# Kernel tuning notes

Measured on AMD Instinct MI355X. Metric: run time of the kernel, lower is better.

The kernel has to match this reference:

```python
"""Hybrid autoregressive decoder trunk: 4 layers of a macaron hybrid block.

Even layers: token mixing by two parallel head groups sharing ONE combined input
projection and ONE output projection:
  A) multi-head latent attention (low-rank q / kv compression, decoupled rotary key),
  B) chunked causal spatial-gating MLP (gMLP SGU over 128-position chunks).
Odd layers: short gated depthwise convolution mixer (LFM2 style).
Every layer: x += 0.5*FFN_pre(norm x); x += Mixer(norm x); x += 0.5*FFN_post(norm x).
Final RMSNorm.

Inputs:  x (BATCH, SEQ, D_MODEL) float32, positions (BATCH, SEQ) int32, weights.
Output:  (BATCH, SEQ, D_MODEL).
"""
import jax, jax.numpy as jnp
from jax import lax

D_MODEL = 1024
BATCH = 1
SEQ = 16384
DEPTH = 4

MLA_HEADS = 8
QK_NOPE_DIM = 64
QK_ROPE_DIM = 32
V_HEAD_DIM = 64
Q_LORA_RANK = 384
KV_LORA_RANK = 256
ROPE_THETA = 10000.0
Q_BLOCK = 128
SG_GROUPS = 8
SG_GROUP_DIM = 64
SG_WIDTH = SG_GROUPS * SG_GROUP_DIM
SG_CHUNK = 128
CONV_WIDTH = D_MODEL
CONV_K = 3
D_FF = 2816
NORM_EPS = 1e-6

MLA_OUT = MLA_HEADS * V_HEAD_DIM
MIX_WIDTH = MLA_OUT + SG_WIDTH
QK_HEAD_DIM = QK_NOPE_DIM + QK_ROPE_DIM
EVEN_IN = Q_LORA_RANK + KV_LORA_RANK + QK_ROPE_DIM + 2 * SG_WIDTH
N_EVEN = (DEPTH + 1) // 2
N_ODD = DEPTH // 2


def rms_norm(x, g):
    x32 = x.astype(jnp.float32)
    y = x32 * lax.rsqrt(jnp.mean(x32 * x32, axis=-1, keepdims=True) + NORM_EPS)
    return (y * g.astype(jnp.float32)).astype(x.dtype)


def swiglu(h, w_gate, w_up, w_down):
    return (jax.nn.silu(h @ w_gate) * (h @ w_up)) @ w_down


def rope_tables(positions):
    inv_freq = ROPE_THETA ** (-jnp.arange(0, QK_ROPE_DIM, 2, dtype=jnp.float32) / QK_ROPE_DIM)
    ang = positions.astype(jnp.float32)[..., None] * inv_freq
    return jnp.cos(ang), jnp.sin(ang)


def apply_rope(t, cos, sin):
    t32 = t.astype(jnp.float32)
    t1, t2 = jnp.split(t32, 2, axis=-1)
    out = jnp.concatenate([t1 * cos - t2 * sin, t1 * sin + t2 * cos], axis=-1)
    return out.astype(t.dtype)


def mla_attention(q_nope, q_rope, k_nope, k_rope, v):
    B, S, H, _ = q_nope.shape
    nb = S // Q_BLOCK
    scale = QK_HEAD_DIM ** -0.5
    k_idx = jnp.arange(S)

    def to_blocks(t):
        return jnp.moveaxis(t.reshape(B, nb, Q_BLOCK, *t.shape[2:]), 1, 0)

    def one_block(args):
        qn, qr, i = args
        s = (jnp.einsum('bqhd,bkhd->bhqk', qn, k_nope, preferred_element_type=jnp.float32)
             + jnp.einsum('bqhr,bkr->bhqk', qr, k_rope, preferred_element_type=jnp.float32)) * scale
        q_idx = i * Q_BLOCK + jnp.arange(Q_BLOCK)
        s = jnp.where(k_idx[None, :] <= q_idx[:, None], s, -jnp.inf)
        p = jax.nn.softmax(s, axis=-1).astype(v.dtype)
        return jnp.einsum('bhqk,bkhd->bqhd', p, v)

    out = lax.map(one_block, (to_blocks(q_nope), to_blocks(q_rope), jnp.arange(nb)))
    return jnp.moveaxis(out, 0, 1).reshape(B, S, H * V_HEAD_DIM)


def spatial_gating(z, sg_norm, sg_w, sg_b):
    u, v = jnp.split(z, 2, axis=-1)
    v = rms_norm(v, sg_norm)
    B, S, _ = v.shape
    nc = S // SG_CHUNK
    v = v.reshape(B, nc, SG_CHUNK, SG_GROUPS, SG_GROUP_DIM)
    w = sg_w * jnp.tril(jnp.ones((SG_CHUNK, SG_CHUNK), dtype=sg_w.dtype))
    mixed = jnp.einsum('gts,bnsgc->bntgc', w, v) + sg_b.T[None, None, :, :, None]
    return u * mixed.reshape(B, S, SG_WIDTH)


def mla_sgu_mixer(h, cos, sin, w_in, q_norm, w_uq, kv_norm, w_ukv, sg_norm, sg_w, sg_b, w_out):
    B, S, _ = h.shape
    proj = h @ w_in
    c_q, c_kv, k_rope, z = jnp.split(
        proj, [Q_LORA_RANK, Q_LORA_RANK + KV_LORA_RANK, Q_LORA_RANK + KV_LORA_RANK + QK_ROPE_DIM], axis=-1)
    q = (rms_norm(c_q, q_norm) @ w_uq).reshape(B, S, MLA_HEADS, QK_HEAD_DIM)
    q_nope = q[..., :QK_NOPE_DIM]
    q_rope = apply_rope(q[..., QK_NOPE_DIM:], cos[:, :, None, :], sin[:, :, None, :])
    k_rope = apply_rope(k_rope, cos, sin)
    kv = (rms_norm(c_kv, kv_norm) @ w_ukv).reshape(B, S, MLA_HEADS, QK_NOPE_DIM + V_HEAD_DIM)
    k_nope, v = kv[..., :QK_NOPE_DIM], kv[..., QK_NOPE_DIM:]
    attn = mla_attention(q_nope, q_rope, k_nope, k_rope, v)
    sg = spatial_gating(jax.nn.gelu(z, approximate=False), sg_norm, sg_w, sg_b)
    return jnp.concatenate([attn, sg], axis=-1) @ w_out


def short_conv_mixer(h, w_in, conv_w, w_out):
    b_gate, c_gate, z = jnp.split(h @ w_in, 3, axis=-1)
    y = lax.conv_general_dilated(
        c_gate * z, conv_w[:, None, :], window_strides=(1,), padding=[(CONV_K - 1, 0)],
        dimension_numbers=('NWC', 'WIO', 'NWC'), feature_group_count=CONV_WIDTH)
    return (b_gate * y) @ w_out


def setup_inputs(seed: int = 0) -> dict:
    key = jax.random.key(seed)
    keys = iter(jax.random.split(key, 32))
    f32 = jnp.float32

    def dense(shape, fan_in):
        return jax.random.normal(next(keys), shape, f32) * (fan_in ** -0.5)

    def gain(shape):
        return 1.0 + 0.1 * jax.random.normal(next(keys), shape, f32)

    x = jax.random.normal(next(keys), (BATCH, SEQ, D_MODEL), f32)
    offset = jax.random.randint(next(keys), (BATCH, 1), 0, 1024, dtype=jnp.int32)
    positions = offset + jnp.arange(SEQ, dtype=jnp.int32)[None, :]
    return {
        "x": x,
        "positions": positions,
        "ffn_pre_norm": gain((DEPTH, D_MODEL)),
        "ffn_pre_w_gate": dense((DEPTH, D_MODEL, D_FF), D_MODEL),
        "ffn_pre_w_up": dense((DEPTH, D_MODEL, D_FF), D_MODEL),
        "ffn_pre_w_down": dense((DEPTH, D_FF, D_MODEL), D_FF),
        "mix_norm": gain((DEPTH, D_MODEL)),
        "ffn_post_norm": gain((DEPTH, D_MODEL)),
        "ffn_post_w_gate": dense((DEPTH, D_MODEL, D_FF), D_MODEL),
        "ffn_post_w_up": dense((DEPTH, D_MODEL, D_FF), D_MODEL),
        "ffn_post_w_down": dense((DEPTH, D_FF, D_MODEL), D_FF),
        "even_w_in": dense((N_EVEN, D_MODEL, EVEN_IN), D_MODEL),
        "q_norm": gain((N_EVEN, Q_LORA_RANK)),
        "w_uq": dense((N_EVEN, Q_LORA_RANK, MLA_HEADS * QK_HEAD_DIM), Q_LORA_RANK),
        "kv_norm": gain((N_EVEN, KV_LORA_RANK)),
        "w_ukv": dense((N_EVEN, KV_LORA_RANK, MLA_HEADS * (QK_NOPE_DIM + V_HEAD_DIM)), KV_LORA_RANK),
        "sg_norm": gain((N_EVEN, SG_WIDTH)),
        "sg_w": dense((N_EVEN, SG_GROUPS, SG_CHUNK, SG_CHUNK), SG_CHUNK),
        "sg_b": gain((N_EVEN, SG_GROUPS, SG_CHUNK)),
        "even_w_out": dense((N_EVEN, MIX_WIDTH, D_MODEL), MIX_WIDTH),
        "conv_w_in": dense((N_ODD, D_MODEL, 3 * CONV_WIDTH), D_MODEL),
        "conv_w": dense((N_ODD, CONV_K, CONV_WIDTH), CONV_K),
        "conv_w_out": dense((N_ODD, CONV_WIDTH, D_MODEL), CONV_WIDTH),
        "final_norm": gain((D_MODEL,)),
    }


def reference(x, positions, ffn_pre_norm, ffn_pre_w_gate, ffn_pre_w_up, ffn_pre_w_down,
              mix_norm, ffn_post_norm, ffn_post_w_gate, ffn_post_w_up, ffn_post_w_down,
              even_w_in, q_norm, w_uq, kv_norm, w_ukv, sg_norm, sg_w, sg_b, even_w_out,
              conv_w_in, conv_w, conv_w_out, final_norm):
    cos, sin = rope_tables(positions)
    for layer in range(DEPTH):
        x = x + 0.5 * swiglu(rms_norm(x, ffn_pre_norm[layer]),
                             ffn_pre_w_gate[layer], ffn_pre_w_up[layer], ffn_pre_w_down[layer])
        h = rms_norm(x, mix_norm[layer])
        if layer % 2 == 0:
            e = layer // 2
            x = x + mla_sgu_mixer(h, cos, sin, even_w_in[e], q_norm[e], w_uq[e], kv_norm[e],
                                  w_ukv[e], sg_norm[e], sg_w[e], sg_b[e], even_w_out[e])
        else:
            o = layer // 2
            x = x + short_conv_mixer(h, conv_w_in[o], conv_w[o], conv_w_out[o])
        x = x + 0.5 * swiglu(rms_norm(x, ffn_post_norm[layer]),
                             ffn_post_w_gate[layer], ffn_post_w_up[layer], ffn_post_w_down[layer])
    return rms_norm(x, final_norm)
```

## Files before the change

kernel.hip:

```cpp
#include <hip/hip_runtime.h>
#include <hip/hip_cooperative_groups.h>
#include <cstdio>
#include <cstdint>
#include <cmath>
namespace cg = cooperative_groups;
namespace pg8 {
#define PG8_LAS __attribute__((address_space(3)))
typedef unsigned short bf16_t;
typedef short bf16x8 __attribute__((ext_vector_type(8)));
typedef float f32x4 __attribute__((ext_vector_type(4)));
typedef unsigned u32x4 __attribute__((ext_vector_type(4)));
constexpr int BM = 256, BK = 64, HALF = 128, HTB = HALF * BK * 2  , STAGE_BYTES = 8 * HTB, NXCD = 8, WGM = 8;

__host__ __device__ __forceinline__ int lds_byte(int r, int c) { const int st = (r >> 4) * 2 + (c >> 5), rr = r & 15, cc = c & 31, ob = rr * 64 + cc * 2; return st * 1024 + (ob ^ (((ob >> 9) & 1) << 5)); }
__host__ __device__ __forceinline__ void stage_rc(int b, int& R, int& C) { const int st = b / 1024, sb = b % 1024, swz = sb ^ (((sb >> 9) & 1) << 5); R = (st >> 1) * 16 + swz / 64; C = (st & 1) * 32 + (swz % 64) / 2; }
__host__ __device__ __forceinline__ int perm32(int rho) { const int n = rho >> 4, i = rho & 15; return 8 * (i >> 2) + 4 * n + (i & 3); }

struct Unit { int pm, pn; };
struct Gemm { const bf16_t* A; const bf16_t* Bt; int M, N, K, lda, ldb; };

struct StaticOrder {
    int nM, nN, nwg, G, c;
    __host__ __device__ void init(int M, int N, int G_, int c_) { nM = M / BM; nN = N / BM; nwg = nM * nN; G = G_; c = c_; }
    __host__ __device__ bool next(int i, Unit& u) const {
// ... 209 lines not shown
typedef short bf16x8 __attribute__((ext_vector_type(8)));
typedef short s16x4 __attribute__((ext_vector_type(4)));
typedef float f32x4 __attribute__((ext_vector_type(4)));
typedef float f32x2 __attribute__((ext_vector_type(2)));
typedef float f32x16 __attribute__((ext_vector_type(16)));
typedef unsigned u32x4 __attribute__((ext_vector_type(4)));
typedef unsigned u32x2 __attribute__((ext_vector_type(2)));

constexpr int S = 16384, DM = 1024, FF = 2816, NGU = 2 * FF;
constexpr int PW = 1792;
constexpr int P_CQ = 0, P_CKV = 384, P_KR = 640, P_U = 768, P_V = 1280;
constexpr int QW = 768;
constexpr float EPS = 1e-6f;
constexpr int NTHREADS = 512, NWAVES = 8;
constexpr int LDS_BYTES = 147456;
constexpr int LDS_MISC = 131072;

constexpr size_t MiB = (size_t)1 << 20;
constexpr size_t OFF_SS = 342 * MiB;
constexpr size_t OFF_ROPE = 2 * MiB;
constexpr size_t OFF_WGU = 4 * MiB;
constexpr size_t OFF_WD = 92 * MiB;
constexpr size_t OFF_WIN = 136 * MiB;
constexpr size_t OFF_WUQ = 143 * MiB;
constexpr size_t OFF_WUKV = 145 * MiB;
constexpr size_t OFF_WOUT = 146 * MiB;
constexpr size_t OFF_WCIN = 150 * MiB;
constexpr size_t OFF_WCOUT = 162 * MiB;
constexpr size_t OFF_XB = 166 * MiB;
constexpr size_t OFF_ACT = 198 * MiB;
constexpr size_t OFF_P = OFF_ACT, OFF_Q = OFF_ACT + 56 * MiB, OFF_KN = OFF_ACT + 80 * MiB, OFF_V = OFF_ACT + 96 * MiB, OFF_MIX = OFF_ACT + 112 * MiB;
constexpr size_t OFF_CZ = OFF_ACT, OFF_BG = OFF_ACT + 32 * MiB, OFF_G = OFF_ACT + 64 * MiB;
constexpr size_t OFF_BAR = 361 * MiB;
constexpr size_t WS_END = 362 * MiB;

struct Params {
    const float* in[24];
    float* out;
    unsigned char* ws;
    float inv_freq[16];
    int step_lo, step_hi;
};

__device__ __forceinline__ float bf2f(unsigned short b) { return __uint_as_float((unsigned)b << 16); }
__device__ __forceinline__ unsigned pk_bf16(float lo, float hi) { return pg8::cvt_pk_bf16(lo, hi); }
__device__ __forceinline__ int crow(int r, int h) { return (r & 3) + 8 * (r >> 2) + 4 * h; }
__device__ __forceinline__ float swap32_max(float v) {
    auto rr = __builtin_amdgcn_permlane32_swap(__float_as_uint(v), __float_as_uint(v), false, false);
    return fmaxf(__uint_as_float(rr[0]), __uint_as_float(rr[1]));
}
__device__ __forceinline__ float swap32_sum(float v) {
    auto rr = __builtin_amdgcn_permlane32_swap(__float_as_uint(v), __float_as_uint(v), false, false);
    return __uint_as_float(rr[0]) + __uint_as_float(rr[1]);
}

__device__ __forceinline__ float row_ss(const float* st, int row, int nsl) {
    const f32x4* q = (const f32x4*)(st + (size_t)row * 16);
    const f32x4 a = q[0], b = q[1];
    float s = ((a[0] + a[1]) + (a[2] + a[3])) + ((b[0] + b[1]) + (b[2] + b[3]));
    if (nsl > 8) { const f32x4 c = q[2]; s += (c[0] + c[1]) + (c[2] + c[3]); }
    if (nsl > 12) { const f32x4 d = q[3]; s += (d[0] + d[1]) + (d[2] + d[3]); }
    return s;
}
__device__ __forceinline__ f32x4 row_ss_part(const float* st, int row, int nsl, int fq) {
    return (4 * fq < nsl) ? ((const f32x4*)(st + (size_t)row * 16))[fq] : (f32x4){0.f, 0.f, 0.f, 0.f};
}
__device__ __forceinline__ float row_ss_fin(const f32x4 v) {
// ... 254 lines not shown
            const int t = idx >> 4, i = idx & 15;
            const float ang = (float)pos[t] * p.inv_freq[i];
            const double a = (double)ang;
            const double k = rint(a * 0.15915494309189535);
            const double r = a - k * 6.283185307179586;
            const double r2 = r * r;
            double ts = r, ssum = r, tc = 1.0, csum = 1.0;
#pragma unroll 1
            for (int q = 1; q <= 15; ++q) {
                tc *= -r2 / (double)((2 * q - 1) * (2 * q)); csum += tc;
                ts *= -r2 / (double)((2 * q) * (2 * q + 1)); ssum += ts;
            }
            cs[idx] = (float)csum; sn[idx] = (float)ssum;
        }
    }
    {
        const float* x = p.in[0]; bf16_t* XB = (bf16_t*)(ws + OFF_XB); float* ss0 = (float*)(ws + OFF_SS);
        for (int row = gw; row < S; row += ngw) {
            const f32x4* xr = (const f32x4*)(x + (size_t)row * DM) + lane;
            float s = 0.f;
#pragma unroll
            for (int j = 0; j < 4; ++j) {
                const f32x4 v = xr[64 * j];
                u32x2 w; w.x = pk_bf16(v[0], v[1]); w.y = pk_bf16(v[2], v[3]);
                ((u32x2*)(XB + (size_t)row * DM) + lane)[64 * j] = w;
                const float a = __uint_as_float(w.x << 16), b = __uint_as_float(w.x & 0xffff0000u), c = __uint_as_float(w.y << 16), d = __uint_as_float(w.y & 0xffff0000u);
                s += (a * a + b * b) + (c * c + d * d);
            }
#pragma unroll
            for (int o = 1; o < 64; o <<= 1) s += __shfl_xor(s, o);
            if (lane < 16) ss0[(size_t)row * 16 + lane] = (lane == 0) ? s : 0.f;
        }
    }
    for (int e = 0; e < 2; ++e) {
        u32x4* z = (u32x4*)((bf16_t*)(ws + OFF_WIN) + (size_t)e * PW * DM + (size_t)672 * DM);
        for (int idx = gw * 64 + lane; idx < 96 * DM / 8; idx += ngw * 64) z[idx] = (u32x4){0u, 0u, 0u, 0u};
    }
    convert_jobs(p, lds, 0, 3, gw, ngw, lane, wave);
}

__device__ __forceinline__ void sgu_unit(LAS unsigned char* lds, int unit, const bf16_t* __restrict__ P, const float* __restrict__ ssv,
                                         const float* __restrict__ sgw, const float* __restrict__ sgb, const float* __restrict__ sgn, bf16_t* __restrict__ MIX) {
    int tid_l = threadIdx.x; asm volatile("" : "+v"(tid_l)); const int tid = tid_l, lane = tid & 63, wid = __builtin_amdgcn_readfirstlane(tid >> 6), r32 = lane & 31, hi = lane >> 5;
    const int chunk = unit >> 1, hf = unit & 1, s0 = chunk * 128;
    LAS float* rv = (LAS float*)lds;
    LAS unsigned short* vT = (LAS unsigned short*)(lds + 1024);
    if (tid < 128) rv[tid] = rsqrtf(row_ss(ssv, s0 + tid, 16) * (1.0f / 512.0f) + EPS);
#pragma unroll
    for (int i = 0; i < 8; ++i) {
        const int c = tid + 512 * i, srow = c >> 5, part = c & 31;
        const u32x4 d = *(const u32x4*)(P + (size_t)(s0 + srow) * PW + P_V + hf * 256 + part * 8);
        LAS unsigned short* dst = vT + (size_t)(part * 8) * 136 + srow;
        dst[0 * 136] = (unsigned short)(d.x & 0xffffu); dst[1 * 136] = (unsigned short)(d.x >> 16);
        dst[2 * 136] = (unsigned short)(d.y & 0xffffu); dst[3 * 136] = (unsigned short)(d.y >> 16);
        dst[4 * 136] = (unsigned short)(d.z & 0xffffu); dst[5 * 136] = (unsigned short)(d.z >> 16);
        dst[6 * 136] = (unsigned short)(d.w & 0xffffu); dst[7 * 136] = (unsigned short)(d.w >> 16);
    }
    __syncthreads();
    const int gl = wid & 3, rh = wid >> 2, g = 4 * hf + gl;
    f32x16 acc[2][2];
#pragma unroll
    for (int a = 0; a < 2; ++a)
#pragma unroll
        for (int b = 0; b < 2; ++b)
#pragma unroll
            for (int r = 0; r < 16; ++r) acc[a][b][r] = 0.f;
#pragma unroll
    for (int mt = 0; mt < 2; ++mt) {
        const int T0 = 64 * rh + 32 * mt, nks = (T0 + 32) >> 4, t = T0 + r32;
        for (int ks = 0; ks < nks; ++ks) {
            const int sb = 16 * ks + 8 * hi;
            const float* wp = sgw + ((size_t)g * 128 + t) * 128 + sb;
            const f32x4 w0 = *(const f32x4*)wp, w1 = *(const f32x4*)(wp + 4);
            const f32x4 q0 = *(const LAS f32x4*)(rv + sb), q1 = *(const LAS f32x4*)(rv + sb + 4);
            float a[8];
#pragma unroll
            for (int j = 0; j < 4; ++j) { a[j] = (sb + j <= t) ? w0[j] * q0[j] : 0.f; a[4 + j] = (sb + 4 + j <= t) ? w1[j] * q1[j] : 0.f; }
            u32x4 aw; aw.x = pk_bf16(a[0], a[1]); aw.y = pk_bf16(a[2], a[3]); aw.z = pk_bf16(a[4], a[5]); aw.w = pk_bf16(a[6], a[7]);
            const bf16x8 af = __builtin_bit_cast(bf16x8, aw);
#pragma unroll
            for (int nt = 0; nt < 2; ++nt) {
                const bf16x8 bfr = *(const LAS bf16x8*)(vT + (size_t)(gl * 64 + 32 * nt + r32) * 136 + sb);
                acc[mt][nt] = __builtin_amdgcn_mfma_f32_32x32x16_bf16(bfr, af, acc[mt][nt], 0, 0, 0);
            }
        }
    }
#pragma unroll
    for (int mt = 0; mt < 2; ++mt) {
        const int tt = 64 * rh + 32 * mt + r32;
        const float bias = sgb[g * 128 + tt];
#pragma unroll
        for (int nt = 0; nt < 2; ++nt)
#pragma unroll
            for (int rg = 0; rg < 4; ++rg) {
                const int col = g * 64 + 32 * nt + 8 * rg + 4 * hi;
                const f32x4 gn = *(const f32x4*)(sgn + col);
                const u32x2 uu = *(const u32x2*)(P + (size_t)(s0 + tt) * PW + P_U + col);
                const float o0 = __uint_as_float(uu.x << 16) * (gn[0] * acc[mt][nt][4 * rg + 0] + bias);
                const float o1 = __uint_as_float(uu.x & 0xffff0000u) * (gn[1] * acc[mt][nt][4 * rg + 1] + bias);
                const float o2 = __uint_as_float(uu.y << 16) * (gn[2] * acc[mt][nt][4 * rg + 2] + bias);
                const float o3 = __uint_as_float(uu.y & 0xffff0000u) * (gn[3] * acc[mt][nt][4 * rg + 3] + bias);
                u32x2 w; w.x = pk_bf16(o0, o1); w.y = pk_bf16(o2, o3);
                *(u32x2*)(MIX + (size_t)(s0 + tt) * DM + 512 + col) = w;
            }
    }
    __syncthreads();
}

constexpr int AT_KSTR = 208, AT_VSTR = 192, AT_KB = 64 * AT_KSTR, AT_VB = 64 * AT_VSTR;
constexpr float ATT_THR = 8.0f;
#define MX3(a, b, c) __builtin_fmaxf(__builtin_fmaxf((a), (b)), (c))
typedef __bf16 bf16x2_t __attribute__((ext_vector_type(2)));
__device__ __forceinline__ unsigned pk2(float lo, float hi) { f32x2 v = {lo, hi}; bf16x2_t b = __builtin_convertvector(v, bf16x2_t); return __builtin_bit_cast(unsigned, b); }
__device__ __forceinline__ float rowmax32(const f32x16& a, const f32x16& b) {
    float x = MX3(a[0], a[1], b[0]), y = MX3(a[2], a[3], b[1]); x = MX3(x, b[2], b[3]);
#pragma unroll
    for (int r = 4; r < 16; r += 4) { x = MX3(x, a[r], a[r + 1]); y = MX3(y, a[r + 2], a[r + 3]); x = MX3(x, b[r], b[r + 1]); y = MX3(y, b[r + 2], b[r + 3]); }
    return swap32_max(__builtin_fmaxf(x, y));
}
__device__ __forceinline__ void attn_kload(bf16x8 (&kf)[12], const LAS unsigned char* Ks, int r32, int hi) {
#pragma unroll
    for (int d0 = 0; d0 < 6; ++d0) {
        kf[2 * d0] = *(const LAS bf16x8*)(Ks + r32 * AT_KSTR + d0 * 32 + hi * 16);
        kf[2 * d0 + 1] = *(const LAS bf16x8*)(Ks + (32 + r32) * AT_KSTR + d0 * 32 + hi * 16);
    }
}
__device__ __forceinline__ void attn_qk(f32x16& s0, f32x16& s1, const bf16x8 (&kf)[12], const bf16x8 (&qf)[6], const f32x16& negm) {
#pragma unroll
    for (int d0 = 0; d0 < 6; ++d0) {
        if (d0 == 0) { s0 = __builtin_amdgcn_mfma_f32_32x32x16_bf16(kf[0], qf[0], negm, 0, 0, 0); s1 = __builtin_amdgcn_mfma_f32_32x32x16_bf16(kf[1], qf[0], negm, 0, 0, 0); }
        else { s0 = __builtin_amdgcn_mfma_f32_32x32x16_bf16(kf[2 * d0], qf[d0], s0, 0, 0, 0); s1 = __builtin_amdgcn_mfma_f32_32x32x16_bf16(kf[2 * d0 + 1], qf[d0], s1, 0, 0, 0); }
    }
}
__device__ __forceinline__ void attn_mask(f32x16& s0, f32x16& s1, int jb, int qrel, int hi) {
#pragma unroll
    for (int r = 0; r < 16; ++r) {
        const int kv = 64 * jb + crow(r, hi);
        if (kv > qrel) s0[r] = -INFINITY;
        if (kv + 32 > qrel) s1[r] = -INFINITY;
    }
}
__device__ __forceinline__ void attn_unit(LAS unsigned char* lds, const bf16_t* __restrict__ Qb, const bf16_t* __restrict__ KN, const bf16_t* __restrict__ Pb,
                                          const bf16_t* __restrict__ Vb, bf16_t* __restrict__ MIX, int h, int qb) {
    int tid_l = threadIdx.x; asm volatile("" : "+v"(tid_l)); const int tid = tid_l, lane = tid & 63, wid = __builtin_amdgcn_readfirstlane(tid >> 6), r32 = lane & 31, hi = lane >> 5;
    const int qrow = qb * 256 + wid * 32 + r32, qrel = 32 * wid + r32;
    bf16x8 qf[6];
    {
        const bf16_t* qp = Qb + (size_t)qrow * QW;
#pragma unroll
        for (int d0 = 0; d0 < 4; ++d0) qf[d0] = *(const bf16x8*)(qp + h * 64 + d0 * 16 + hi * 8);
#pragma unroll
        for (int d0 = 4; d0 < 6; ++d0) qf[d0] = *(const bf16x8*)(qp + 512 + h * 32 + (d0 - 4) * 16 + hi * 8);
    }
    const int NT = 4 * qb + 4;
    const int ra = tid / 12, pa = tid - ra * 12;
    const int cb = 512 + tid, rb = cb / 12, pb = cb - rb * 12;
    const bf16_t* srcA = pa < 8 ? KN + (size_t)ra * 512 + h * 64 + pa * 8 : Pb + (size_t)ra * PW + P_KR + (pa - 8) * 8;
    const size_t strA = pa < 8 ? (size_t)64 * 512 : (size_t)64 * PW;
    const bf16_t* srcB = pb < 8 ? KN + (size_t)rb * 512 + h * 64 + pb * 8 : Pb + (size_t)rb * PW + P_KR + (pb - 8) * 8;
    const size_t strB = pb < 8 ? (size_t)64 * 512 : (size_t)64 * PW;
    const bf16_t* srcV = Vb + (size_t)(tid >> 3) * 512 + h * 64 + (tid & 7) * 8;
    const int dstA = ra * AT_KSTR + pa * 16, dstB = rb * AT_KSTR + pb * 16, dstV = 3 * AT_KB + (tid >> 3) * AT_VSTR + (tid & 7) * 16;
    const bool hasB = tid < 256;
    u32x4 ga, gb = (u32x4){0u, 0u, 0u, 0u}, gv;
    ga = *(const u32x4*)srcA; gv = *(const u32x4*)srcV; if (hasB) gb = *(const u32x4*)srcB;
    *(LAS u32x4*)(lds + dstA) = ga; *(LAS u32x4*)(lds + dstV) = gv; if (hasB) *(LAS u32x4*)(lds + dstB) = gb;
    ga = *(const u32x4*)(srcA + strA); if (hasB) gb = *(const u32x4*)(srcB + strB);
    *(LAS u32x4*)(lds + AT_KB + dstA) = ga; if (hasB) *(LAS u32x4*)(lds + AT_KB + dstB) = gb;
    __syncthreads();
    float mref = 0.f, lrun = 0.f, mxc;
    f32x16 o0, o1, negm, sA0, sA1, sB0, sB1;
#pragma unroll
    for (int r = 0; r < 16; ++r) { o0[r] = 0.f; o1[r] = 0.f; negm[r] = 0.f; }
    const int i16 = lane & 15, vq = i16 >> 2, vp = i16 & 3, vblk = (lane >> 4) & 1;
    const int voff = 3 * AT_KB + (4 * hi + vq) * AT_VSTR + vblk * 32 + vp * 8;
    const bool lead = wid < 4;
    const int wofs = lead ? 1 : 0;
    if (lead) {
        ga = *(const u32x4*)(srcA + 2 * strA); if (hasB) gb = *(const u32x4*)(srcB + 2 * strB); gv = *(const u32x4*)(srcV + (size_t)64 * 512);
        *(LAS u32x4*)(lds + 2 * AT_KB + dstA) = ga; if (hasB) *(LAS u32x4*)(lds + 2 * AT_KB + dstB) = gb; *(LAS u32x4*)(lds + AT_VB + dstV) = gv;
    }
    { bf16x8 kf0[12]; attn_kload(kf0, lds, r32, hi); attn_qk(sA0, sA1, kf0, qf, negm); }
    if (qb == 0) attn_mask(sA0, sA1, 0, qrel, hi);
    mref = rowmax32(sA0, sA1);
#pragma unroll
    for (int r = 0; r < 16; ++r) { sA0[r] -= mref; sA1[r] -= mref; negm[r] = -mref; }
    mxc = 0.f;
    bf16x8 pf[4];
    int m3 = 0;
#define ATT_M3(x) (((x) >= 3) ? (x) - 3 : (x))
#define ATT_BAR() do { asm volatile("s_waitcnt lgkmcnt(0)" ::: "memory"); __builtin_amdgcn_s_barrier(); asm volatile("" ::: "memory"); } while (0)
#define ATT_PART_B(N0, N1, VS) do { \
        const LAS unsigned char* Vs = lds + voff + (VS) * AT_VB; \
        s16x4 vlo[8], vhi[8]; \
        _Pragma("unroll") for (int ks = 0; ks < 4; ++ks) { \
            _Pragma("unroll") for (int db = 0; db < 2; ++db) { \
                const LAS unsigned char* vp0 = Vs + ks * 16 * AT_VSTR + db * 64; \
                vlo[ks * 2 + db] = __builtin_bit_cast(s16x4, __builtin_amdgcn_ds_read_tr16_b64_v4i16((LAS s16x4*)vp0)); \
                vhi[ks * 2 + db] = __builtin_bit_cast(s16x4, __builtin_amdgcn_ds_read_tr16_b64_v4i16((LAS s16x4*)(vp0 + 8 * AT_VSTR))); } } \
        __builtin_amdgcn_sched_barrier(0); \
        _Pragma("unroll") for (int ks = 0; ks < 4; ++ks) { \
            _Pragma("unroll") for (int db = 0; db < 2; ++db) { \
                const s16x4 lo = vlo[ks * 2 + db], hh = vhi[ks * 2 + db]; \
                const bf16x8 vf = (bf16x8){lo[0], lo[1], lo[2], lo[3], hh[0], hh[1], hh[2], hh[3]}; \
                if (db == 0) o0 = __builtin_amdgcn_mfma_f32_32x32x16_bf16(vf, pf[ks], o0, 0, 0, 0); \
                else o1 = __builtin_amdgcn_mfma_f32_32x32x16_bf16(vf, pf[ks], o1, 0, 0, 0); } } \
        mxc = rowmax32(N0, N1); \
        _Pragma("unroll") for (int i_ = 0; i_ < 8; ++i_) { __builtin_amdgcn_sched_group_barrier(0x008, 1, 1); __builtin_amdgcn_sched_group_barrier(0x002, 3, 1); } \
        __builtin_amdgcn_sched_barrier(0); \
    } while (0)
#define ATT_STEP(C0, C1, N0, N1, T) do { \
        const int t_ = (T), w_ = t_ + wofs; \
        if (w_ + 2 < NT) { ga = *(const u32x4*)(srcA + (size_t)(w_ + 2) * strA); if (hasB) gb = *(const u32x4*)(srcB + (size_t)(w_ + 2) * strB); } \
        if (w_ + 1 < NT) gv = *(const u32x4*)(srcV + (size_t)(w_ + 1) * 64 * 512); \
        if (t_ > 0) ATT_PART_B(C0, C1, ATT_M3(m3 + 2)); \
        if (lead) ATT_BAR(); \
        if (__any(mxc > ATT_THR)) { \
            const float dl = fmaxf(mxc, 0.f); mref += dl; const float al = __builtin_amdgcn_exp2f(-dl); lrun *= al; \
            _Pragma("unroll") for (int r = 0; r < 16; ++r) { C0[r] -= dl; C1[r] -= dl; negm[r] = -mref; o0[r] *= al; o1[r] *= al; } \
        } \
        const LAS unsigned char* Kn = lds + ATT_M3(m3 + 1) * AT_KB; \
        bf16x8 kf[12]; attn_kload(kf, Kn, r32, hi); \
        __builtin_amdgcn_sched_barrier(0); \
        attn_qk(N0, N1, kf, qf, negm); \
        float ps0 = 0.f, ps1 = 0.f, ps2 = 0.f, ps3 = 0.f; \
        _Pragma("unroll") for (int r = 0; r < 16; r += 2) { C0[r] = __builtin_amdgcn_exp2f(C0[r]); C1[r] = __builtin_amdgcn_exp2f(C1[r]); C0[r + 1] = __builtin_amdgcn_exp2f(C0[r + 1]); C1[r + 1] = __builtin_amdgcn_exp2f(C1[r + 1]); \
            ps0 += C0[r]; ps1 += C1[r]; ps2 += C0[r + 1]; ps3 += C1[r + 1]; } \
        lrun += (ps0 + ps1) + (ps2 + ps3); \
        _Pragma("unroll") for (int ks = 0; ks < 2; ++ks) { \
            u32x4 w0, w1; \
            w0.x = pk2(C0[8 * ks + 0], C0[8 * ks + 1]); w0.y = pk2(C0[8 * ks + 2], C0[8 * ks + 3]); w0.z = pk2(C0[8 * ks + 4], C0[8 * ks + 5]); w0.w = pk2(C0[8 * ks + 6], C0[8 * ks + 7]); \
            w1.x = pk2(C1[8 * ks + 0], C1[8 * ks + 1]); w1.y = pk2(C1[8 * ks + 2], C1[8 * ks + 3]); w1.z = pk2(C1[8 * ks + 4], C1[8 * ks + 5]); w1.w = pk2(C1[8 * ks + 6], C1[8 * ks + 7]); \
            asm volatile("" : "+v"(w0), "+v"(w1)); \
            pf[ks] = __builtin_bit_cast(bf16x8, w0); pf[2 + ks] = __builtin_bit_cast(bf16x8, w1); } \
        asm volatile("" : "+v"(lrun)); \
        _Pragma("unroll") for (int i_ = 0; i_ < 12; ++i_) { __builtin_amdgcn_sched_group_barrier(0x008, 1, 0); __builtin_amdgcn_sched_group_barrier(0x002, 7, 0); } \
        __builtin_amdgcn_sched_barrier(0); \
        if (t_ + 1 >= 4 * qb) attn_mask(N0, N1, t_ + 1 - 4 * qb, qrel, hi); \
        if (w_ + 2 < NT) { LAS unsigned char* kd = lds + ATT_M3(m3 + 2 + wofs) * AT_KB; *(LAS u32x4*)(kd + dstA) = ga; if (hasB) *(LAS u32x4*)(kd + dstB) = gb; } \
        if (w_ + 1 < NT) *(LAS u32x4*)(lds + ATT_M3(m3 + 1 + wofs) * AT_VB + dstV) = gv; \
        if (!lead) ATT_BAR(); \
        m3 = ATT_M3(m3 + 1); \
    } while (0)
    for (int t = 0; t < NT; t += 2) {
        ATT_STEP(sA0, sA1, sB0, sB1, t);
        ATT_STEP(sB0, sB1, sA0, sA1, t + 1);
    }
    ATT_PART_B(sA0, sA1, ATT_M3(m3 + 2));
    __syncthreads();
#undef ATT_STEP
#undef ATT_PART_B
#undef ATT_BAR
#undef ATT_M3
    const float inv = 1.0f / swap32_sum(lrun);
    bf16_t* op = MIX + (size_t)qrow * DM + h * 64 + 4 * hi;
#pragma unroll
    for (int rg = 0; rg < 4; ++rg) {
        u32x2 w0, w1;
        w0.x = pk_bf16(o0[4 * rg] * inv, o0[4 * rg + 1] * inv); w0.y = pk_bf16(o0[4 * rg + 2] * inv, o0[4 * rg + 3] * inv);
        w1.x = pk_bf16(o1[4 * rg] * inv, o1[4 * rg + 1] * inv); w1.y = pk_bf16(o1[4 * rg + 2] * inv, o1[4 * rg + 3] * inv);
        *(u32x2*)(op + 8 * rg) = w0; *(u32x2*)(op + 32 + 8 * rg) = w1;
    }
}

__global__ void __launch_bounds__(NTHREADS, 2) mega_fwd(Params p) {
    extern __shared__ __attribute__((aligned(16))) unsigned char lds_raw[];
    LAS unsigned char* lds = (LAS unsigned char*)lds_raw;
    cg::grid_group grid = cg::this_grid();
    const int G = gridDim.x, bid = blockIdx.x;
    const int ngw = G * NWAVES;
#define LAUNDER_TID() int tid_l = threadIdx.x; asm volatile("" : "+v"(tid_l)); const int tid = tid_l, lane = tid & 63, wave = __builtin_amdgcn_readfirstlane(tid >> 6), gw = bid * NWAVES + wave; (void)tid; (void)lane; (void)gw;
    unsigned char* ws = p.ws;
    float* ssb = (float*)(ws + OFF_SS);
    bf16_t* XB = (bf16_t*)(ws + OFF_XB);
    const float* cs = (const float*)(ws + OFF_ROPE); const float* sn = cs + S * 16;
    int st = 0;
    const int lo = p.step_lo, hi_ = p.step_hi;
    const bool single = (lo == 0 && hi_ >= 1000);
#define RUN (st >= lo && st < hi_)
#define SYNC() do { if (single) xcd_barrier(xbar); ++st; } while (0)

    volatile LAS unsigned* xst = (volatile LAS unsigned*)(lds + LDS_MISC);
    if (threadIdx.x < 2) xst[threadIdx.x] = 0u;
    __syncthreads();
    XcdBarrier xbar; xbar.bar = (unsigned*)(ws + OFF_BAR); xbar.x = 0; xbar.st = xst;
    if (single) xbar = xcd_barrier_post((unsigned*)(ws + OFF_BAR), xst);
// ... 37 lines not shown
                for (int gi = 0; gi < ng; ++gi) {
                    if (RUN) {
                        pg8::Gemm g; pg8::StaticOrder So; EpiRow E;
                        g.M = S; E.split_tiles = 0; E.split_stride = 0; E.gelu_from = 1 << 20; E.rope_pn = -1; E.rope_bj = -1; E.rope_wc = 0; E.cs = cs; E.sn = sn;
                        E.stat_map = 0ull; E.stb = ss_cq;
                        if (!even) {
                            g.A = XB; g.lda = DM; g.K = DM; g.ldb = DM; g.Bt = (const bf16_t*)(ws + OFF_WCIN) + (size_t)e * 3072 * DM + (size_t)2048 * DM; g.N = 1024;
                            E.O = (bf16_t*)(ws + OFF_BG); E.ldo = DM; E.ss = ss_in; E.inv_dim = 1.0f / DM; E.nsl = 16;
                        } else if (gi == 0) {
                            g.A = XB; g.lda = DM; g.K = DM; g.ldb = DM; g.Bt = (const bf16_t*)(ws + OFF_WIN) + (size_t)e * PW * DM; g.N = PW;
                            E.O = (bf16_t*)(ws + OFF_P); E.ldo = PW; E.ss = ss_in; E.inv_dim = 1.0f / DM; E.nsl = 16;
                            E.gelu_from = 3; E.rope_pn = 2; E.rope_bj = 1; E.rope_wc = 0;
                            E.stat_map = 0x1ull | (0x1ull << 4) | (0x1ull << 8) | (0x2ull << 12) | (0x2ull << 16) | (0x3ull << 40) | (0x3ull << 44) | (0x3ull << 48) | (0x3ull << 52);
                        } else if (gi == 1) {
                            g.A = (const bf16_t*)(ws + OFF_P) + P_CKV; g.lda = PW; g.K = 256; g.ldb = 256; g.Bt = (const bf16_t*)(ws + OFF_WUKV) + (size_t)e * 1024 * 256; g.N = 1024;
                            E.O = (bf16_t*)(ws + OFF_KN); E.ldo = 512; E.split_tiles = 2; E.split_stride = (OFF_V - OFF_KN) / 2; E.ss = ss_ckv; E.inv_dim = 1.0f / 256.0f; E.nsl = 8;
                        } else {
                            g.A = (const bf16_t*)(ws + OFF_P) + P_CQ; g.lda = PW; g.K = 384; g.ldb = 384; g.Bt = (const bf16_t*)(ws + OFF_WUQ) + (size_t)e * 768 * 384; g.N = 768;
                            E.O = (bf16_t*)(ws + OFF_Q); E.ldo = QW; E.ss = ss_cq; E.inv_dim = 1.0f / 384.0f; E.nsl = 12; E.rope_pn = 2; E.rope_bj = -1;
                        }
                        So.init(S, g.N, G, bid);
                        pg8::gemm_phase<EpiRow, pg8::StaticOrder, true, true>(lds, g, So, E);
                    }
                    if (even && gi == 0) SYNC();
                }
            }
            SYNC();
            if (!is_ffn) {
                if (RUN) {
                    if (even) {
                        const bf16_t* P = (const bf16_t*)(ws + OFF_P);
                        bf16_t* MIX = (bf16_t*)(ws + OFF_MIX);
                        for (int u = bid; u < 256; u += G)
                            sgu_unit(lds, u, P, ss_v, p.in[17] + (size_t)e * 8 * 128 * 128, p.in[18] + (size_t)e * 8 * 128, p.in[16] + (size_t)e * 512, MIX);
                        for (int u = bid; u < 256; u += G) {
                            const int h = u & 7, s = u >> 3;
                            attn_unit(lds, (const bf16_t*)(ws + OFF_Q), (const bf16_t*)(ws + OFF_KN), P, (const bf16_t*)(ws + OFF_V), MIX, h, 63 - s);
                            attn_unit(lds, (const bf16_t*)(ws + OFF_Q), (const bf16_t*)(ws + OFF_KN), P, (const bf16_t*)(ws + OFF_V), MIX, h, s);
                        }
                    } else {
                        const bf16_t* CZ = (const bf16_t*)(ws + OFF_CZ); const bf16_t* BG = (const bf16_t*)(ws + OFF_BG); bf16_t* Gb = (bf16_t*)(ws + OFF_G);
                        const float* cw = p.in[21] + (size_t)e * 3 * DM;
                        LAUNDER_TID();
                        for (int idx = bid * NTHREADS + tid; idx < S * 128; idx += G * NTHREADS) {
                            const int t = idx >> 7, c8 = (idx & 127) * 8;
                            const u32x4 z0 = *(const u32x4*)(CZ + (size_t)t * DM + c8);
                            const u32x4 z1 = t >= 1 ? *(const u32x4*)(CZ + (size_t)(t - 1) * DM + c8) : (u32x4){0u, 0u, 0u, 0u};
                            const u32x4 z2 = t >= 2 ? *(const u32x4*)(CZ + (size_t)(t - 2) * DM + c8) : (u32x4){0u, 0u, 0u, 0u};
                            const u32x4 bg = *(const u32x4*)(BG + (size_t)t * DM + c8);
                            float o[8];
#pragma unroll
                            for (int i = 0; i < 4; ++i) {
#pragma unroll
                                for (int hlf = 0; hlf < 2; ++hlf) {
                                    const int c = c8 + 2 * i + hlf;
                                    const float a0 = hlf ? __uint_as_float(z0[i] & 0xffff0000u) : __uint_as_float(z0[i] << 16);
                                    const float a1 = hlf ? __uint_as_float(z1[i] & 0xffff0000u) : __uint_as_float(z1[i] << 16);
                                    const float a2 = hlf ? __uint_as_float(z2[i] & 0xffff0000u) : __uint_as_float(z2[i] << 16);
                                    const float bb = hlf ? __uint_as_float(bg[i] & 0xffff0000u) : __uint_as_float(bg[i] << 16);
                                    o[2 * i + hlf] = bb * (cw[c] * a2 + cw[DM + c] * a1 + cw[2 * DM + c] * a0);
                                }
                            }
                            u32x4 w; w.x = pk_bf16(o[0], o[1]); w.y = pk_bf16(o[2], o[3]); w.z = pk_bf16(o[4], o[5]); w.w = pk_bf16(o[6], o[7]);
                            *(u32x4*)(Gb + (size_t)t * DM + c8) = w;
                        }
                    }
                }
// ... 74 lines not shown
```

Baseline: 3.684 ms.

## Precompute masked bf16 SGU weights and simplify attention to double-buffered pipeline

The SGU spatial weights are converted once to causally masked bf16 in a workspace region during setup. The per-row rsqrt norm scale is then folded into the transposed V tile instead of into the weight fragments, and all weight, U, gain and bias loads are hoisted ahead of the MFMA loop. That loop now runs a full 8 k-steps with no causal bounds. Separately, the attention loop drops its triple-buffered, lead/trail split-barrier schedule for a simpler double-buffered one with a single __syncthreads per step. This trades some overlap between waves for less bookkeeping. The SGU side skips less causal work but avoids per-step fp32 weight loads and conversions.

```diff
diff --git a/kernel.hip b/kernel.hip
--- a/kernel.hip
+++ b/kernel.hip
@@ -265,7 +265,8 @@
 constexpr size_t OFF_P = OFF_ACT, OFF_Q = OFF_ACT + 56 * MiB, OFF_KN = OFF_ACT + 80 * MiB, OFF_V = OFF_ACT + 96 * MiB, OFF_MIX = OFF_ACT + 112 * MiB;
 constexpr size_t OFF_CZ = OFF_ACT, OFF_BG = OFF_ACT + 32 * MiB, OFF_G = OFF_ACT + 64 * MiB;
 constexpr size_t OFF_BAR = 361 * MiB;
-constexpr size_t WS_END = 362 * MiB;
+constexpr size_t OFF_WSG = 362 * MiB;
+constexpr size_t WS_END = 363 * MiB;
 
 struct Params {
     const float* in[24];
@@ -586,6 +587,14 @@
             if (lane < 16) ss0[(size_t)row * 16 + lane] = (lane == 0) ? s : 0.f;
         }
     }
+    {
+        const float* sw = p.in[17]; unsigned* wo = (unsigned*)(ws + OFF_WSG);
+        for (int i = gw * 64 + lane; i < 2 * 8 * 128 * 64; i += ngw * 64) {
+            const int tt = (i >> 6) & 127, s2 = (i & 63) * 2;
+            const f32x2 v = *(const f32x2*)(sw + (size_t)i * 2);
+            wo[i] = pk_bf16(s2 <= tt ? v[0] : 0.f, s2 + 1 <= tt ? v[1] : 0.f);
+        }
+    }
     for (int e = 0; e < 2; ++e) {
         u32x4* z = (u32x4*)((bf16_t*)(ws + OFF_WIN) + (size_t)e * PW * DM + (size_t)672 * DM);
         for (int idx = gw * 64 + lane; idx < 96 * DM / 8; idx += ngw * 64) z[idx] = (u32x4){0u, 0u, 0u, 0u};
@@ -594,24 +603,48 @@
 }
 
 __device__ __forceinline__ void sgu_unit(LAS unsigned char* lds, int unit, const bf16_t* __restrict__ P, const float* __restrict__ ssv,
-                                         const float* __restrict__ sgw, const float* __restrict__ sgb, const float* __restrict__ sgn, bf16_t* __restrict__ MIX) {
+                                         const bf16_t* __restrict__ wsg, const float* __restrict__ sgb, const float* __restrict__ sgn, bf16_t* __restrict__ MIX) {
     int tid_l = threadIdx.x; asm volatile("" : "+v"(tid_l)); const int tid = tid_l, lane = tid & 63, wid = __builtin_amdgcn_readfirstlane(tid >> 6), r32 = lane & 31, hi = lane >> 5;
     const int chunk = unit >> 1, hf = unit & 1, s0 = chunk * 128;
     LAS float* rv = (LAS float*)lds;
     LAS unsigned short* vT = (LAS unsigned short*)(lds + 1024);
+    u32x4 d[8];
+#pragma unroll
+    for (int i = 0; i < 8; ++i) { const int c = tid + 512 * i, srow = c & 127, part = c >> 7; d[i] = *(const u32x4*)(P + (size_t)(s0 + srow) * PW + P_V + hf * 256 + part * 8); }
     if (tid < 128) rv[tid] = rsqrtf(row_ss(ssv, s0 + tid, 16) * (1.0f / 512.0f) + EPS);
+    const int gl = wid & 3, rh = wid >> 2, g = 4 * hf + gl;
+    bf16x8 af[2][8];
+#pragma unroll
+    for (int mt = 0; mt < 2; ++mt)
+#pragma unroll
+        for (int ks = 0; ks < 8; ++ks) af[mt][ks] = *(const bf16x8*)(wsg + ((size_t)g * 128 + 64 * rh + 32 * mt + r32) * 128 + 16 * ks + 8 * hi);
+    u32x2 uu[2][2][4];
+#pragma unroll
+    for (int mt = 0; mt < 2; ++mt)
+#pragma unroll
+        for (int nt = 0; nt < 2; ++nt)
+#pragma unroll
+            for (int rg = 0; rg < 4; ++rg) uu[mt][nt][rg] = *(const u32x2*)(P + (size_t)(s0 + 64 * rh + 32 * mt + r32) * PW + P_U + g * 64 + 32 * nt + 8 * rg + 4 * hi);
+    f32x4 gnv[2][4]; float biasv[2];
+#pragma unroll
+    for (int nt = 0; nt < 2; ++nt)
+#pragma unroll
+        for (int rg = 0; rg < 4; ++rg) gnv[nt][rg] = *(const f32x4*)(sgn + g * 64 + 32 * nt + 8 * rg + 4 * hi);
+#pragma unroll
+    for (int mt = 0; mt < 2; ++mt) biasv[mt] = sgb[g * 128 + 64 * rh + 32 * mt + r32];
+    __syncthreads();
 #pragma unroll
     for (int i = 0; i < 8; ++i) {
-        const int c = tid + 512 * i, srow = c >> 5, part = c & 31;
-        const u32x4 d = *(const u32x4*)(P + (size_t)(s0 + srow) * PW + P_V + hf * 256 + part * 8);
+        const int c = tid + 512 * i, srow = c & 127, part = c >> 7;
+        const float r = rv[srow];
         LAS unsigned short* dst = vT + (size_t)(part * 8) * 136 + srow;
-        dst[0 * 136] = (unsigned short)(d.x & 0xffffu); dst[1 * 136] = (unsigned short)(d.x >> 16);
-        dst[2 * 136] = (unsigned short)(d.y & 0xffffu); dst[3 * 136] = (unsigned short)(d.y >> 16);
-        dst[4 * 136] = (unsigned short)(d.z & 0xffffu); dst[5 * 136] = (unsigned short)(d.z >> 16);
-        dst[6 * 136] = (unsigned short)(d.w & 0xffffu); dst[7 * 136] = (unsigned short)(d.w >> 16);
+#pragma unroll
+        for (int q = 0; q < 4; ++q) {
+            const unsigned pk = pk_bf16(__uint_as_float(d[i][q] << 16) * r, __uint_as_float(d[i][q] & 0xffff0000u) * r);
+            dst[(2 * q) * 136] = (unsigned short)(pk & 0xffffu); dst[(2 * q + 1) * 136] = (unsigned short)(pk >> 16);
+        }
     }
     __syncthreads();
-    const int gl = wid & 3, rh = wid >> 2, g = 4 * hf + gl;
     f32x16 acc[2][2];
 #pragma unroll
     for (int a = 0; a < 2; ++a)
@@ -620,40 +653,29 @@
 #pragma unroll
             for (int r = 0; r < 16; ++r) acc[a][b][r] = 0.f;
 #pragma unroll
-    for (int mt = 0; mt < 2; ++mt) {
-        const int T0 = 64 * rh + 32 * mt, nks = (T0 + 32) >> 4, t = T0 + r32;
-        for (int ks = 0; ks < nks; ++ks) {
-            const int sb = 16 * ks + 8 * hi;
-            const float* wp = sgw + ((size_t)g * 128 + t) * 128 + sb;
-            const f32x4 w0 = *(const f32x4*)wp, w1 = *(const f32x4*)(wp + 4);
-            const f32x4 q0 = *(const LAS f32x4*)(rv + sb), q1 = *(const LAS f32x4*)(rv + sb + 4);
-            float a[8];
-#pragma unroll
-            for (int j = 0; j < 4; ++j) { a[j] = (sb + j <= t) ? w0[j] * q0[j] : 0.f; a[4 + j] = (sb + 4 + j <= t) ? w1[j] * q1[j] : 0.f; }
-            u32x4 aw; aw.x = pk_bf16(a[0], a[1]); aw.y = pk_bf16(a[2], a[3]); aw.z = pk_bf16(a[4], a[5]); aw.w = pk_bf16(a[6], a[7]);
-            const bf16x8 af = __builtin_bit_cast(bf16x8, aw);
+    for (int mt = 0; mt < 2; ++mt)
+#pragma unroll
+        for (int ks = 0; ks < 8; ++ks)
 #pragma unroll
             for (int nt = 0; nt < 2; ++nt) {
-                const bf16x8 bfr = *(const LAS bf16x8*)(vT + (size_t)(gl * 64 + 32 * nt + r32) * 136 + sb);
-                acc[mt][nt] = __builtin_amdgcn_mfma_f32_32x32x16_bf16(bfr, af, acc[mt][nt], 0, 0, 0);
+                const bf16x8 bfr = *(const LAS bf16x8*)(vT + (size_t)(gl * 64 + 32 * nt + r32) * 136 + 16 * ks + 8 * hi);
+                acc[mt][nt] = __builtin_amdgcn_mfma_f32_32x32x16_bf16(bfr, af[mt][ks], acc[mt][nt], 0, 0, 0);
             }
-        }
-    }
 #pragma unroll
     for (int mt = 0; mt < 2; ++mt) {
         const int tt = 64 * rh + 32 * mt + r32;
-        const float bias = sgb[g * 128 + tt];
+        const float bias = biasv[mt];
 #pragma unroll
         for (int nt = 0; nt < 2; ++nt)
 #pragma unroll
             for (int rg = 0; rg < 4; ++rg) {
                 const int col = g * 64 + 32 * nt + 8 * rg + 4 * hi;
-                const f32x4 gn = *(const f32x4*)(sgn + col);
-                const u32x2 uu = *(const u32x2*)(P + (size_t)(s0 + tt) * PW + P_U + col);
-                const float o0 = __uint_as_float(uu.x << 16) * (gn[0] * acc[mt][nt][4 * rg + 0] + bias);
-                const float o1 = __uint_as_float(uu.x & 0xffff0000u) * (gn[1] * acc[mt][nt][4 * rg + 1] + bias);
-                const float o2 = __uint_as_float(uu.y << 16) * (gn[2] * acc[mt][nt][4 * rg + 2] + bias);
-                const float o3 = __uint_as_float(uu.y & 0xffff0000u) * (gn[3] * acc[mt][nt][4 * rg + 3] + bias);
+                const f32x4 gn = gnv[nt][rg];
+                const u32x2 uv = uu[mt][nt][rg];
+                const float o0 = __uint_as_float(uv.x << 16) * (gn[0] * acc[mt][nt][4 * rg + 0] + bias);
+                const float o1 = __uint_as_float(uv.x & 0xffff0000u) * (gn[1] * acc[mt][nt][4 * rg + 1] + bias);
+                const float o2 = __uint_as_float(uv.y << 16) * (gn[2] * acc[mt][nt][4 * rg + 2] + bias);
+                const float o3 = __uint_as_float(uv.y & 0xffff0000u) * (gn[3] * acc[mt][nt][4 * rg + 3] + bias);
                 u32x2 w; w.x = pk_bf16(o0, o1); w.y = pk_bf16(o2, o3);
                 *(u32x2*)(MIX + (size_t)(s0 + tt) * DM + 512 + col) = w;
             }
@@ -714,7 +736,7 @@
     const bf16_t* srcB = pb < 8 ? KN + (size_t)rb * 512 + h * 64 + pb * 8 : Pb + (size_t)rb * PW + P_KR + (pb - 8) * 8;
     const size_t strB = pb < 8 ? (size_t)64 * 512 : (size_t)64 * PW;
     const bf16_t* srcV = Vb + (size_t)(tid >> 3) * 512 + h * 64 + (tid & 7) * 8;
-    const int dstA = ra * AT_KSTR + pa * 16, dstB = rb * AT_KSTR + pb * 16, dstV = 3 * AT_KB + (tid >> 3) * AT_VSTR + (tid & 7) * 16;
+    const int dstA = ra * AT_KSTR + pa * 16, dstB = rb * AT_KSTR + pb * 16, dstV = 2 * AT_KB + (tid >> 3) * AT_VSTR + (tid & 7) * 16;
     const bool hasB = tid < 256;
     u32x4 ga, gb = (u32x4){0u, 0u, 0u, 0u}, gv;
     ga = *(const u32x4*)srcA; gv = *(const u32x4*)srcV; if (hasB) gb = *(const u32x4*)srcB;
@@ -727,31 +749,47 @@
 #pragma unroll
     for (int r = 0; r < 16; ++r) { o0[r] = 0.f; o1[r] = 0.f; negm[r] = 0.f; }
     const int i16 = lane & 15, vq = i16 >> 2, vp = i16 & 3, vblk = (lane >> 4) & 1;
-    const int voff = 3 * AT_KB + (4 * hi + vq) * AT_VSTR + vblk * 32 + vp * 8;
-    const bool lead = wid < 4;
-    const int wofs = lead ? 1 : 0;
-    if (lead) {
-        ga = *(const u32x4*)(srcA + 2 * strA); if (hasB) gb = *(const u32x4*)(srcB + 2 * strB); gv = *(const u32x4*)(srcV + (size_t)64 * 512);
-        *(LAS u32x4*)(lds + 2 * AT_KB + dstA) = ga; if (hasB) *(LAS u32x4*)(lds + 2 * AT_KB + dstB) = gb; *(LAS u32x4*)(lds + AT_VB + dstV) = gv;
-    }
+    const int voff = 2 * AT_KB + (4 * hi + vq) * AT_VSTR + vblk * 32 + vp * 8;
     { bf16x8 kf0[12]; attn_kload(kf0, lds, r32, hi); attn_qk(sA0, sA1, kf0, qf, negm); }
     if (qb == 0) attn_mask(sA0, sA1, 0, qrel, hi);
     mref = rowmax32(sA0, sA1);
 #pragma unroll
     for (int r = 0; r < 16; ++r) { sA0[r] -= mref; sA1[r] -= mref; negm[r] = -mref; }
     mxc = 0.f;
-    bf16x8 pf[4];
-    int m3 = 0;
-#define ATT_M3(x) (((x) >= 3) ? (x) - 3 : (x))
-#define ATT_BAR() do { asm volatile("s_waitcnt lgkmcnt(0)" ::: "memory"); __builtin_amdgcn_s_barrier(); asm volatile("" ::: "memory"); } while (0)
-#define ATT_PART_B(N0, N1, VS) do { \
-        const LAS unsigned char* Vs = lds + voff + (VS) * AT_VB; \
+#define ATT_STEP(C0, C1, N0, N1, T) do { \
+        const int t_ = (T); const bool more1 = (t_ + 1 < NT), more2 = (t_ + 2 < NT); \
+        if (more2) { ga = *(const u32x4*)(srcA + (size_t)(t_ + 2) * strA); if (hasB) gb = *(const u32x4*)(srcB + (size_t)(t_ + 2) * strB); } \
+        if (more1) gv = *(const u32x4*)(srcV + (size_t)(t_ + 1) * 64 * 512); \
+        if (__any(mxc > ATT_THR)) { \
+            const float dl = fmaxf(mxc, 0.f); mref += dl; const float al = __builtin_amdgcn_exp2f(-dl); lrun *= al; \
+            _Pragma("unroll") for (int r = 0; r < 16; ++r) { C0[r] -= dl; C1[r] -= dl; negm[r] = -mref; o0[r] *= al; o1[r] *= al; } \
+        } \
+        const LAS unsigned char* Kn = lds + ((t_ + 1) & 1) * AT_KB; \
+        bf16x8 kf[12]; attn_kload(kf, Kn, r32, hi); \
+        __builtin_amdgcn_sched_barrier(0); \
+        attn_qk(N0, N1, kf, qf, negm); \
+        float ps0 = 0.f, ps1 = 0.f, ps2 = 0.f, ps3 = 0.f; \
+        _Pragma("unroll") for (int r = 0; r < 16; r += 2) { C0[r] = __builtin_amdgcn_exp2f(C0[r]); C1[r] = __builtin_amdgcn_exp2f(C1[r]); C0[r + 1] = __builtin_amdgcn_exp2f(C0[r + 1]); C1[r + 1] = __builtin_amdgcn_exp2f(C1[r + 1]); \
+            ps0 += C0[r]; ps1 += C1[r]; ps2 += C0[r + 1]; ps3 += C1[r + 1]; } \
+        lrun += (ps0 + ps1) + (ps2 + ps3); \
+        bf16x8 pf[4]; \
+        _Pragma("unroll") for (int ks = 0; ks < 2; ++ks) { \
+            u32x4 w0, w1; \
+            w0.x = pk2(C0[8 * ks + 0], C0[8 * ks + 1]); w0.y = pk2(C0[8 * ks + 2], C0[8 * ks + 3]); w0.z = pk2(C0[8 * ks + 4], C0[8 * ks + 5]); w0.w = pk2(C0[8 * ks + 6], C0[8 * ks + 7]); \
+            w1.x = pk2(C1[8 * ks + 0], C1[8 * ks + 1]); w1.y = pk2(C1[8 * ks + 2], C1[8 * ks + 3]); w1.z = pk2(C1[8 * ks + 4], C1[8 * ks + 5]); w1.w = pk2(C1[8 * ks + 6], C1[8 * ks + 7]); \
+            asm volatile("" : "+v"(w0), "+v"(w1)); \
+            pf[ks] = __builtin_bit_cast(bf16x8, w0); pf[2 + ks] = __builtin_bit_cast(bf16x8, w1); } \
+        asm volatile("" : "+v"(lrun)); \
+        _Pragma("unroll") for (int i_ = 0; i_ < 12; ++i_) { __builtin_amdgcn_sched_group_barrier(0x008, 1, 0); __builtin_amdgcn_sched_group_barrier(0x002, 7, 0); } \
+        __builtin_amdgcn_sched_barrier(0); \
+        const LAS unsigned char* Vs = lds + voff + (t_ & 1) * AT_VB; \
         s16x4 vlo[8], vhi[8]; \
         _Pragma("unroll") for (int ks = 0; ks < 4; ++ks) { \
             _Pragma("unroll") for (int db = 0; db < 2; ++db) { \
                 const LAS unsigned char* vp0 = Vs + ks * 16 * AT_VSTR + db * 64; \
                 vlo[ks * 2 + db] = __builtin_bit_cast(s16x4, __builtin_amdgcn_ds_read_tr16_b64_v4i16((LAS s16x4*)vp0)); \
                 vhi[ks * 2 + db] = __builtin_bit_cast(s16x4, __builtin_amdgcn_ds_read_tr16_b64_v4i16((LAS s16x4*)(vp0 + 8 * AT_VSTR))); } } \
+        if (t_ + 1 >= 4 * qb) attn_mask(N0, N1, t_ + 1 - 4 * qb, qrel, hi); \
         __builtin_amdgcn_sched_barrier(0); \
         _Pragma("unroll") for (int ks = 0; ks < 4; ++ks) { \
             _Pragma("unroll") for (int db = 0; db < 2; ++db) { \
@@ -762,50 +800,15 @@
         mxc = rowmax32(N0, N1); \
         _Pragma("unroll") for (int i_ = 0; i_ < 8; ++i_) { __builtin_amdgcn_sched_group_barrier(0x008, 1, 1); __builtin_amdgcn_sched_group_barrier(0x002, 3, 1); } \
         __builtin_amdgcn_sched_barrier(0); \
-    } while (0)
-#define ATT_STEP(C0, C1, N0, N1, T) do { \
-        const int t_ = (T), w_ = t_ + wofs; \
-        if (w_ + 2 < NT) { ga = *(const u32x4*)(srcA + (size_t)(w_ + 2) * strA); if (hasB) gb = *(const u32x4*)(srcB + (size_t)(w_ + 2) * strB); } \
-        if (w_ + 1 < NT) gv = *(const u32x4*)(srcV + (size_t)(w_ + 1) * 64 * 512); \
-        if (t_ > 0) ATT_PART_B(C0, C1, ATT_M3(m3 + 2)); \
-        if (lead) ATT_BAR(); \
-        if (__any(mxc > ATT_THR)) { \
-            const float dl = fmaxf(mxc, 0.f); mref += dl; const float al = __builtin_amdgcn_exp2f(-dl); lrun *= al; \
-            _Pragma("unroll") for (int r = 0; r < 16; ++r) { C0[r] -= dl; C1[r] -= dl; negm[r] = -mref; o0[r] *= al; o1[r] *= al; } \
-        } \
-        const LAS unsigned char* Kn = lds + ATT_M3(m3 + 1) * AT_KB; \
-        bf16x8 kf[12]; attn_kload(kf, Kn, r32, hi); \
-        __builtin_amdgcn_sched_barrier(0); \
-        attn_qk(N0, N1, kf, qf, negm); \
-        float ps0 = 0.f, ps1 = 0.f, ps2 = 0.f, ps3 = 0.f; \
-        _Pragma("unroll") for (int r = 0; r < 16; r += 2) { C0[r] = __builtin_amdgcn_exp2f(C0[r]); C1[r] = __builtin_amdgcn_exp2f(C1[r]); C0[r + 1] = __builtin_amdgcn_exp2f(C0[r + 1]); C1[r + 1] = __builtin_amdgcn_exp2f(C1[r + 1]); \
-            ps0 += C0[r]; ps1 += C1[r]; ps2 += C0[r + 1]; ps3 += C1[r + 1]; } \
-        lrun += (ps0 + ps1) + (ps2 + ps3); \
-        _Pragma("unroll") for (int ks = 0; ks < 2; ++ks) { \
-            u32x4 w0, w1; \
-            w0.x = pk2(C0[8 * ks + 0], C0[8 * ks + 1]); w0.y = pk2(C0[8 * ks + 2], C0[8 * ks + 3]); w0.z = pk2(C0[8 * ks + 4], C0[8 * ks + 5]); w0.w = pk2(C0[8 * ks + 6], C0[8 * ks + 7]); \
-            w1.x = pk2(C1[8 * ks + 0], C1[8 * ks + 1]); w1.y = pk2(C1[8 * ks + 2], C1[8 * ks + 3]); w1.z = pk2(C1[8 * ks + 4], C1[8 * ks + 5]); w1.w = pk2(C1[8 * ks + 6], C1[8 * ks + 7]); \
-            asm volatile("" : "+v"(w0), "+v"(w1)); \
-            pf[ks] = __builtin_bit_cast(bf16x8, w0); pf[2 + ks] = __builtin_bit_cast(bf16x8, w1); } \
-        asm volatile("" : "+v"(lrun)); \
-        _Pragma("unroll") for (int i_ = 0; i_ < 12; ++i_) { __builtin_amdgcn_sched_group_barrier(0x008, 1, 0); __builtin_amdgcn_sched_group_barrier(0x002, 7, 0); } \
-        __builtin_amdgcn_sched_barrier(0); \
-        if (t_ + 1 >= 4 * qb) attn_mask(N0, N1, t_ + 1 - 4 * qb, qrel, hi); \
-        if (w_ + 2 < NT) { LAS unsigned char* kd = lds + ATT_M3(m3 + 2 + wofs) * AT_KB; *(LAS u32x4*)(kd + dstA) = ga; if (hasB) *(LAS u32x4*)(kd + dstB) = gb; } \
-        if (w_ + 1 < NT) *(LAS u32x4*)(lds + ATT_M3(m3 + 1 + wofs) * AT_VB + dstV) = gv; \
-        if (!lead) ATT_BAR(); \
-        m3 = ATT_M3(m3 + 1); \
+        if (more2) { LAS unsigned char* kd = lds + (t_ & 1) * AT_KB; *(LAS u32x4*)(kd + dstA) = ga; if (hasB) *(LAS u32x4*)(kd + dstB) = gb; } \
+        if (more1) *(LAS u32x4*)(lds + ((t_ + 1) & 1) * AT_VB + dstV) = gv; \
+        __syncthreads(); \
     } while (0)
     for (int t = 0; t < NT; t += 2) {
         ATT_STEP(sA0, sA1, sB0, sB1, t);
         ATT_STEP(sB0, sB1, sA0, sA1, t + 1);
     }
-    ATT_PART_B(sA0, sA1, ATT_M3(m3 + 2));
-    __syncthreads();
 #undef ATT_STEP
-#undef ATT_PART_B
-#undef ATT_BAR
-#undef ATT_M3
     const float inv = 1.0f / swap32_sum(lrun);
     bf16_t* op = MIX + (size_t)qrow * DM + h * 64 + 4 * hi;
 #pragma unroll
@@ -909,7 +912,7 @@
                         const bf16_t* P = (const bf16_t*)(ws + OFF_P);
                         bf16_t* MIX = (bf16_t*)(ws + OFF_MIX);
                         for (int u = bid; u < 256; u += G)
-                            sgu_unit(lds, u, P, ss_v, p.in[17] + (size_t)e * 8 * 128 * 128, p.in[18] + (size_t)e * 8 * 128, p.in[16] + (size_t)e * 512, MIX);
+                            sgu_unit(lds, u, P, ss_v, (const bf16_t*)(ws + OFF_WSG) + (size_t)e * 8 * 128 * 128, p.in[18] + (size_t)e * 8 * 128, p.in[16] + (size_t)e * 512, MIX);
                         for (int u = bid; u < 256; u += G) {
                             const int h = u & 7, s = u >> 3;
                             attn_unit(lds, (const bf16_t*)(ws + OFF_Q), (const bf16_t*)(ws + OFF_KN), P, (const bf16_t*)(ws + OFF_V), MIX, h, 63 - s);
```

New measurement: 3.628 ms, median of 2. About the same (-1.5%).
